# Optimization experiments

Measured on AMD Instinct MI355X. Metric: run time of the kernel, lower is better.

The kernel has to match this reference:

```python
"""Hybrid bidirectional encoder trunk (2 layers) applied to two request groups with shared weights.

Per layer (sandwich RMSNorm around every sub-layer, post-norm output added to the residual):
  1. half-step SwiGLU FFN (macaron, residual weight 1/2)
  2. parallel token mixers on one normalised input, from ONE combined input projection:
     A) Conformer convolution module (GLU -> centred depthwise conv w=31 -> LayerNorm -> swish -> pointwise)
     B) bidirectional multi-scale retention (chunkwise recurrent, forward + backward scans with separate decays)
     branches merged by per-channel sigmoid gates computed from the input, then one output projection
  3. cross-attention (4 heads) into 256 memory tokens
  4. half-step SwiGLU FFN (macaron, residual weight 1/2)

Inputs:  x_prompt (BATCH, SEQ, D_MODEL), x_sample (DEC_BATCH, DEC_SEQ, D_MODEL),
         mem_prompt (BATCH, 256, D_MODEL), mem_sample (DEC_BATCH, 256, D_MODEL), weights stacked over DEPTH.
Outputs: (y_prompt (BATCH, SEQ, D_MODEL), y_sample (DEC_BATCH, DEC_SEQ, D_MODEL)).
"""
import jax, jax.numpy as jnp
from jax import lax

D_MODEL = 1024
BATCH = 8
SEQ = 4096
DEPTH = 2
DEC_BATCH = 1
DEC_SEQ = 16384

N_MEM = 256
D_FF = 2816
CONV_DIM = 512
CONV_WIDTH = 31
RET_HEADS = 8
RET_HEAD_DIM = 64
RET_DIM = RET_HEADS * RET_HEAD_DIM
RET_CHUNK = 128
XATTN_HEADS = 4
XATTN_HEAD_DIM = D_MODEL // XATTN_HEADS
ROPE_BASE = 10000.0
NORM_EPS = 1e-6
N_NORMS = 8
IN_COLS = 2 * CONV_DIM + 4 * RET_DIM + 2 * D_MODEL


def rmsnorm(x, g):
    xf = x.astype(jnp.float32)
    y = xf * lax.rsqrt(jnp.mean(xf * xf, axis=-1, keepdims=True) + NORM_EPS)
    return (y * g.astype(jnp.float32)).astype(x.dtype)


def swiglu_ffn(h, w_gu, w_down):
    gate, up = jnp.split(h @ w_gu, 2, axis=-1)
    return (jax.nn.silu(gate) * up) @ w_down


def rotary(x):
    s, dh = x.shape[1], x.shape[-1]
    half = dh // 2
    inv_freq = ROPE_BASE ** (-jnp.arange(half, dtype=jnp.float32) / half)
    ang = jnp.arange(s, dtype=jnp.float32)[:, None] * inv_freq[None, :]
    cos = jnp.cos(ang)[None, :, None, :]
    sin = jnp.sin(ang)[None, :, None, :]
    xf = x.astype(jnp.float32)
    x1, x2 = xf[..., :half], xf[..., half:]
    return jnp.concatenate([x1 * cos - x2 * sin, x1 * sin + x2 * cos], axis=-1)


def retention_direction(q, k, v, decay_param, include_diag):
    b, s, h, dh = q.shape
    c = RET_CHUNK
    n = s // c
    qc = q.reshape(b, n, c, h, dh)
    kc = k.reshape(b, n, c, h, dh)
    vc = v.reshape(b, n, c, h, dh)
    log_gamma = -jnp.exp(decay_param.astype(jnp.float32))
    pos = jnp.arange(c, dtype=jnp.float32)
    rel = pos[:, None] - pos[None, :]
    mask = (rel >= 0) if include_diag else (rel > 0)
    intra_decay = jnp.where(mask[None], jnp.exp(log_gamma[:, None, None] * jnp.where(mask, rel, 0.0)[None]), 0.0)
    scores = jnp.einsum('bnihd,bnjhd->bnhij', qc, kc) * intra_decay[None, None]
    intra = jnp.einsum('bnhij,bnjhd->bnihd', scores, vc)
    k_dec = jnp.exp(log_gamma[None, :] * (c - 1.0 - pos)[:, None])
    chunk_kv = jnp.einsum('bnjhd,bnjhe->nbhde', kc * k_dec[None, None, :, :, None], vc)
    chunk_decay = jnp.exp(log_gamma * c)[None, :, None, None]

    def step(state, kv):
        return state * chunk_decay + kv, state

    _, prev = lax.scan(step, jnp.zeros((b, h, dh, dh), jnp.float32), chunk_kv)
    q_dec = jnp.exp(log_gamma[None, :] * (pos + 1.0)[:, None])
    cross = jnp.einsum('bnihd,nbhde->bnihe', qc * q_dec[None, None, :, :, None], prev)
    return (intra + cross).reshape(b, s, h, dh)


def retention_branch(q, k, v, g, decay_fwd, decay_bwd, gn_g, w_out):
    b, s, _ = q.shape
    shp = (b, s, RET_HEADS, RET_HEAD_DIM)
    qr = rotary(q.reshape(shp))
    kr = rotary(k.reshape(shp)) * (RET_HEAD_DIM ** -0.5)
    vf = v.reshape(shp).astype(jnp.float32)
    fwd = retention_direction(qr, kr, vf, decay_fwd, True)
    bwd = jnp.flip(retention_direction(jnp.flip(qr, 1), jnp.flip(kr, 1), jnp.flip(vf, 1), decay_bwd, False), 1)
    y = fwd + bwd
    mu = jnp.mean(y, axis=-1, keepdims=True)
    var = jnp.mean(jnp.square(y - mu), axis=-1, keepdims=True)
    y = (y - mu) * lax.rsqrt(var + NORM_EPS) * gn_g.astype(jnp.float32).reshape(RET_HEADS, RET_HEAD_DIM)
    y = y.reshape(b, s, RET_DIM).astype(q.dtype)
    return (jax.nn.silu(g) * y) @ w_out


def conformer_conv_branch(a, dw_w, dw_b, ln_g, ln_b, w_pw):
    val, gate = jnp.split(a, 2, axis=-1)
    u = val * jax.nn.sigmoid(gate)
    pad = CONV_WIDTH // 2
    u = lax.conv_general_dilated(u, dw_w[:, None, :].astype(u.dtype), window_strides=(1,), padding=[(pad, pad)],
                                 dimension_numbers=('NWC', 'WIO', 'NWC'), feature_group_count=CONV_DIM) + dw_b
    uf = u.astype(jnp.float32)
    mu = jnp.mean(uf, axis=-1, keepdims=True)
    var = jnp.mean(jnp.square(uf - mu), axis=-1, keepdims=True)
    uf = (uf - mu) * lax.rsqrt(var + NORM_EPS) * ln_g.astype(jnp.float32) + ln_b.astype(jnp.float32)
    return jax.nn.silu(uf).astype(a.dtype) @ w_pw


def memory_cross_attention(h, mem, mem_g, w_q, w_kv, w_o):
    b, s, _ = h.shape
    m = mem.shape[1]
    q = (h @ w_q).reshape(b, s, XATTN_HEADS, XATTN_HEAD_DIM)
    kv = (rmsnorm(mem, mem_g) @ w_kv).reshape(b, m, 2, XATTN_HEADS, XATTN_HEAD_DIM)
    k, v = kv[:, :, 0], kv[:, :, 1]
    logits = jnp.einsum('bshd,bmhd->bhsm', q.astype(jnp.float32), k.astype(jnp.float32)) * (XATTN_HEAD_DIM ** -0.5)
    p = jax.nn.softmax(logits, axis=-1).astype(v.dtype)
    o = jnp.einsum('bhsm,bmhd->bshd', p, v).reshape(b, s, D_MODEL)
    return o @ w_o


def trunk(x, mem, norm_g, ffn1_w_gu, ffn1_w_down, w_in, conv_dw_w, conv_dw_b, conv_ln_g, conv_ln_b, conv_w_pw,
          ret_decay_fwd, ret_decay_bwd, ret_gn_g, ret_w_out, gate_b, w_mix_out, mem_norm_g,
          xattn_w_q, xattn_w_kv, xattn_w_o, ffn2_w_gu, ffn2_w_down):
    splits = [2 * CONV_DIM, 2 * CONV_DIM + RET_DIM, 2 * CONV_DIM + 2 * RET_DIM,
              2 * CONV_DIM + 3 * RET_DIM, 2 * CONV_DIM + 4 * RET_DIM]
    for l in range(DEPTH):
        f = swiglu_ffn(rmsnorm(x, norm_g[l, 0]), ffn1_w_gu[l], ffn1_w_down[l])
        x = x + 0.5 * rmsnorm(f, norm_g[l, 1])
        h = rmsnorm(x, norm_g[l, 2])
        proj = h @ w_in[l]
        conv_in, q, k, v, g, gate_logits = jnp.split(proj, splits, axis=-1)
        conv_out = conformer_conv_branch(conv_in, conv_dw_w[l], conv_dw_b[l], conv_ln_g[l], conv_ln_b[l], conv_w_pw[l])
        ret_out = retention_branch(q, k, v, g, ret_decay_fwd[l], ret_decay_bwd[l], ret_gn_g[l], ret_w_out[l])
        gate_conv, gate_ret = jnp.split(jax.nn.sigmoid(gate_logits + gate_b[l]), 2, axis=-1)
        mixed = (gate_conv * conv_out + gate_ret * ret_out) @ w_mix_out[l]
        x = x + rmsnorm(mixed, norm_g[l, 3])
        a = memory_cross_attention(rmsnorm(x, norm_g[l, 4]), mem, mem_norm_g[l], xattn_w_q[l], xattn_w_kv[l], xattn_w_o[l])
        x = x + rmsnorm(a, norm_g[l, 5])
        f = swiglu_ffn(rmsnorm(x, norm_g[l, 6]), ffn2_w_gu[l], ffn2_w_down[l])
        x = x + 0.5 * rmsnorm(f, norm_g[l, 7])
    return x


def setup_inputs(seed: int = 0) -> dict:
    key = jax.random.key(seed)
    ks = jax.random.split(key, 32)

    def w(k, shape, fan_in):
        return jax.random.normal(k, shape, jnp.float32) * (fan_in ** -0.5)

    def gain(k, shape):
        return 1.0 + 0.05 * jax.random.normal(k, shape, jnp.float32)

    def small(k, shape):
        return 0.02 * jax.random.normal(k, shape, jnp.float32)

    decay_base = jnp.log(-jnp.log1p(-(2.0 ** (-5.0 - jnp.arange(RET_HEADS, dtype=jnp.float32)))))
    return {
        'x_prompt': jax.random.normal(ks[0], (BATCH, SEQ, D_MODEL), jnp.float32),
        'x_sample': jax.random.normal(ks[1], (DEC_BATCH, DEC_SEQ, D_MODEL), jnp.float32),
        'mem_prompt': jax.random.normal(ks[2], (BATCH, N_MEM, D_MODEL), jnp.float32),
        'mem_sample': jax.random.normal(ks[3], (DEC_BATCH, N_MEM, D_MODEL), jnp.float32),
        'norm_g': gain(ks[4], (DEPTH, N_NORMS, D_MODEL)),
        'ffn1_w_gu': w(ks[5], (DEPTH, D_MODEL, 2 * D_FF), D_MODEL),
        'ffn1_w_down': w(ks[6], (DEPTH, D_FF, D_MODEL), D_FF),
        'w_in': w(ks[7], (DEPTH, D_MODEL, IN_COLS), D_MODEL),
        'conv_dw_w': w(ks[8], (DEPTH, CONV_WIDTH, CONV_DIM), CONV_WIDTH),
        'conv_dw_b': small(ks[9], (DEPTH, CONV_DIM)),
        'conv_ln_g': gain(ks[10], (DEPTH, CONV_DIM)),
        'conv_ln_b': small(ks[11], (DEPTH, CONV_DIM)),
        'conv_w_pw': w(ks[12], (DEPTH, CONV_DIM, D_MODEL), CONV_DIM),
        'ret_decay_fwd': decay_base[None, :] + 0.1 * jax.random.normal(ks[13], (DEPTH, RET_HEADS), jnp.float32),
        'ret_decay_bwd': decay_base[None, :] + 0.1 * jax.random.normal(ks[14], (DEPTH, RET_HEADS), jnp.float32),
        'ret_gn_g': gain(ks[15], (DEPTH, RET_DIM)),
        'ret_w_out': w(ks[16], (DEPTH, RET_DIM, D_MODEL), RET_DIM),
        'gate_b': small(ks[17], (DEPTH, 2 * D_MODEL)),
        'w_mix_out': w(ks[18], (DEPTH, D_MODEL, D_MODEL), D_MODEL),
        'mem_norm_g': gain(ks[19], (DEPTH, D_MODEL)),
        'xattn_w_q': w(ks[20], (DEPTH, D_MODEL, D_MODEL), D_MODEL),
        'xattn_w_kv': w(ks[21], (DEPTH, D_MODEL, 2 * D_MODEL), D_MODEL),
        'xattn_w_o': w(ks[22], (DEPTH, D_MODEL, D_MODEL), D_MODEL),
        'ffn2_w_gu': w(ks[23], (DEPTH, D_MODEL, 2 * D_FF), D_MODEL),
        'ffn2_w_down': w(ks[24], (DEPTH, D_FF, D_MODEL), D_FF),
    }


def reference(x_prompt, x_sample, mem_prompt, mem_sample, norm_g, ffn1_w_gu, ffn1_w_down, w_in,
              conv_dw_w, conv_dw_b, conv_ln_g, conv_ln_b, conv_w_pw, ret_decay_fwd, ret_decay_bwd,
              ret_gn_g, ret_w_out, gate_b, w_mix_out, mem_norm_g, xattn_w_q, xattn_w_kv, xattn_w_o,
              ffn2_w_gu, ffn2_w_down):
    y_prompt = trunk(x_prompt, mem_prompt, norm_g, ffn1_w_gu, ffn1_w_down, w_in, conv_dw_w, conv_dw_b,
                     conv_ln_g, conv_ln_b, conv_w_pw, ret_decay_fwd, ret_decay_bwd, ret_gn_g, ret_w_out,
                     gate_b, w_mix_out, mem_norm_g, xattn_w_q, xattn_w_kv, xattn_w_o, ffn2_w_gu, ffn2_w_down)
    y_sample = trunk(x_sample, mem_sample, norm_g, ffn1_w_gu, ffn1_w_down, w_in, conv_dw_w, conv_dw_b,
                     conv_ln_g, conv_ln_b, conv_w_pw, ret_decay_fwd, ret_decay_bwd, ret_gn_g, ret_w_out,
                     gate_b, w_mix_out, mem_norm_g, xattn_w_q, xattn_w_kv, xattn_w_o, ffn2_w_gu, ffn2_w_down)
    return (y_prompt, y_sample)
```

## Files before the change

kernel.hip:

```cpp
#include <hip/hip_runtime.h>
#include <hip/hip_bf16.h>
#include <hip/hip_cooperative_groups.h>
#include <cstdio>
#include <cmath>
namespace cg = cooperative_groups;

#ifndef PROBE
#define PROBE 0
#endif
#ifndef SINGLE_LAUNCH
#define SINGLE_LAUNCH 1
#endif

#define DEV __device__ __forceinline__
typedef unsigned short bf16_t;
typedef short bf16x8 __attribute__((ext_vector_type(8)));
typedef short bf16x4 __attribute__((ext_vector_type(4)));
typedef float f32x4 __attribute__((ext_vector_type(4)));
typedef unsigned u32x4 __attribute__((ext_vector_type(4)));
typedef unsigned u32x2 __attribute__((ext_vector_type(2)));

constexpr int TG = 16384;
constexpr int NGRP = 3;
constexpr int PC = 5120;
constexpr int C_Q = 1024, C_K = 1536, C_V = 2048, C_G = 2560, C_GC = 3072, C_GR = 4096;
constexpr int NTHREADS = 512;
constexpr int LDS_BYTES = 131072 + 16;

constexpr size_t O_GU1 = 0, O_D1 = 5767168, O_IN = 8650752, O_PW = 13893632, O_RO = 14417920, O_MIX = 14942208,
                 O_Q = 15990784, O_KV = 17039360, O_O = 19136512, O_GU2 = 20185088, O_D2 = 25952256, WL = 28835840;
constexpr size_t WS_WT = 0;
constexpr size_t WS_ROT = WS_WT + 2 * WL * 2;
constexpr size_t WS_MEMN = WS_ROT + (size_t)16384 * 32 * 8;
constexpr size_t WS_KMEM = WS_MEMN + (size_t)2 * 2304 * 1024 * 2;
constexpr size_t WS_VMEMT = WS_KMEM + (size_t)2 * 2304 * 1024 * 2;
constexpr size_t WS_H = WS_VMEMT + (size_t)2 * 2304 * 1024 * 2;
constexpr size_t WS_HID = WS_H + (size_t)TG * 1024 * 2;
constexpr size_t WS_KVST = WS_HID;
constexpr size_t WS_PREV = WS_HID + 33554432;
constexpr size_t WS_MIXB = WS_HID + 50331648;
constexpr size_t WS_PROJ = WS_HID + (size_t)TG * 2816 * 2;
constexpr size_t WS_F = WS_PROJ;
constexpr size_t WS_QB = WS_PROJ + 67108864;
constexpr size_t WS_OB = WS_PROJ + 100663296;
constexpr size_t WS_CV = WS_PROJ + (size_t)TG * PC * 2;
constexpr size_t WS_RT = WS_CV + (size_t)TG * 512 * 2;
constexpr size_t WS_BAR = WS_RT + (size_t)TG * 512 * 2;
constexpr size_t WS_END = WS_BAR + 16384;

struct Params {
    const float* in[25];
    float* out;
    unsigned char* ws;
    float inv_freq[32];
    int ph_begin, ph_end;
};

extern __shared__ __attribute__((aligned(16))) unsigned char g_lds[];

DEV unsigned cvt_pk_bf16(float lo, float hi) { unsigned r; asm("v_cvt_pk_bf16_f32 %0, %1, %2" : "=v"(r) : "v"(lo), "v"(hi)); return r; }
DEV bf16_t f2bf(float v) { return (bf16_t)(cvt_pk_bf16(v, 0.f) & 0xffffu); }
DEV float bf2f(bf16_t v) { return __uint_as_float((unsigned)v << 16); }
DEV float bflo(unsigned v) { return __uint_as_float(v << 16); }
DEV float bfhi(unsigned v) { return __uint_as_float(v & 0xffff0000u); }
DEV float sigmoidf_(float x) { return __builtin_amdgcn_rcpf(1.f + __expf(-x)); }
DEV float siluf_(float x) { return x * __builtin_amdgcn_rcpf(1.f + __expf(-x)); }
DEV float wave_sum(float v) {
#pragma unroll
    for (int o = 32; o > 0; o >>= 1) v += __shfl_xor(v, o);
    return v;
}

DEV int launder_v(int v) { asm volatile("" : "+v"(v)); return v; }
DEV int launder_s(int v) { asm volatile("" : "+s"(v)); return v; }
#define TIDX launder_v((int)threadIdx.x)
#define BIDX launder_s((int)blockIdx.x)
constexpr int BM = 256, BK = 64, HALF = 128, HT = HALF * BK, NXCD = 8, WGM = 8;
DEV int lds_byte(int r, int c) {
    int st = (r >> 4) * 2 + (c >> 5), rr = r & 15, cc = c & 31, ob = rr * 64 + cc * 2;
    return st * 1024 + (ob ^ (((ob >> 9) & 1) << 5));
}
DEV void stage_rc(int b, int& R, int& C) {
    int st = b / 1024, sb = b % 1024, swz = sb ^ (((sb >> 9) & 1) << 5);
    R = (st >> 1) * 16 + swz / 64; C = (st & 1) * 32 + (swz % 64) / 2;
}

#define LAS __attribute__((address_space(3)))
enum { EPI_F32 = 0, EPI_BF16 = 1, EPI_SWIGLU = 2, EPI_PROJ = 3, EPI_MIX = 4, EPI_KV = 5 };

struct GemmDesc {
    const bf16_t* A; const bf16_t* Bt; int M, N, K, epi;
    void* out;
    const bf16_t* A2; const bf16_t* Bt2; int K2;
    const bf16_t* proj;
    const float* gate_b;
    bf16_t* out2;
    size_t bt_layer_stride;
};

template <int EPI> DEV void gemm_phase(const GemmDesc& g) {
    LAS unsigned char* lds = (LAS unsigned char*)g_lds;
    const int tid = TIDX, wid = __builtin_amdgcn_readfirstlane(tid >> 6), lane = tid & 63, wr = wid >> 2, wc = wid & 3, fr = lane & 15, fq = lane >> 4;
    const int K = g.K, nt = K / BK;
    const int nM = g.M / BM, nN = g.N / BM, nwg = nM * nN, G = gridDim.x, cblk = BIDX;
    const bool dual = (EPI == EPI_MIX);
    unsigned voff[2];
#pragma unroll
    for (int i = 0; i < 2; ++i) { int R, C; stage_rc(tid * 16 + i * 8192, R, C); voff[i] = (unsigned)(R * K + C) * 2u; }
    const size_t kstep = (size_t)(BK * 2), hstep = (size_t)HALF * K * 2, tstep = 2 * hstep;
    const unsigned ldsw = (unsigned)wid * 1024u;
    const int aoff = lds_byte(wr * 64 + fr, fq * 8), boff = lds_byte(wc * 32 + fr, fq * 8);
#define PG_SA(b, h) (((b) * 2 + (h)) * (HT * 2))
#define PG_SB(b, h) ((4 + (b) * 2 + (h)) * (HT * 2))
#define PG_STAGE(bufoff, gbase) do { _Pragma("unroll") for (int _i = 0; _i < 2; ++_i) \
        __builtin_amdgcn_global_load_lds((const unsigned*)((const char*)(gbase) + voff[_i]), (LAS unsigned*)(lds + (bufoff) + ldsw + _i * 8192), 16, 0, 0); } while (0)
#define PG_LDA(dst, b, h) do { _Pragma("unroll") for (int m = 0; m < 4; ++m) _Pragma("unroll") for (int k = 0; k < 2; ++k) dst[m][k] = *(const LAS bf16x8*)(lds + PG_SA(b, h) + aoff + m * 2048 + k * 1024); } while (0)
#define PG_LDB(dst, b, h) do { _Pragma("unroll") for (int n = 0; n < 2; ++n) _Pragma("unroll") for (int k = 0; k < 2; ++k) dst[n][k] = *(const LAS bf16x8*)(lds + PG_SB(b, h) + boff + n * 2048 + k * 1024); } while (0)
#define PG_MMA(ai, bj, Af, Bf) do { __builtin_amdgcn_s_setprio(1); _Pragma("unroll") for (int m = 0; m < 4; ++m) _Pragma("unroll") for (int n = 0; n < 2; ++n) _Pragma("unroll") for (int k = 0; k < 2; ++k) \
        acc[ai][bj][m][n] = __builtin_amdgcn_mfma_f32_16x16x32_bf16(Bf[n][k], Af[m][k], acc[ai][bj][m][n], 0, 0, 0); __builtin_amdgcn_s_setprio(0); } while (0)
#define PG_WAIT_V(n) asm volatile("s_waitcnt vmcnt(" #n ")" ::: "memory")
#define PG_WAIT_L(n) asm volatile("s_waitcnt lgkmcnt(" #n ")" ::: "memory")
#define PG_BAR __builtin_amdgcn_s_barrier()
#define PG_SCHED __builtin_amdgcn_sched_barrier(0)
#define PG_NEXT(i, pm_, pn_, seg_, ok_) do { const int _ti = dual ? ((i) >> 1) : (i); seg_ = dual ? ((i) & 1) : 0; const int _L = _ti * G + cblk; ok_ = _L < nwg; \
        if (ok_) { int wgid = _L; { const int q = nwg / NXCD, r = nwg % NXCD, xcd = wgid % NXCD, off = wgid / NXCD; wgid = (xcd < r ? xcd * (q + 1) : r * (q + 1) + (xcd - r) * q) + off; } \
          const int nig = WGM * nN, gid = wgid / nig, fm = gid * WGM, gsz = (nM - fm) < WGM ? (nM - fm) : WGM; pm_ = fm + ((wgid % nig) % gsz); pn_ = (wgid % nig) / gsz; } } while (0)
#define PG_ABASE(pm_, seg_) ((const char*)((seg_) ? g.A2 : g.A) + (size_t)(pm_) * tstep)
#define PG_BBASE(pm_, pn_, seg_) ((const char*)((seg_) ? g.Bt2 : g.Bt) + ((EPI == EPI_KV && (pm_) >= 9) ? g.bt_layer_stride * 2 : (size_t)0) + (size_t)(pn_) * tstep)
    int pm = 0, pn = 0, seg = 0, npm = 0, npn = 0, nseg = 0, ui = 0; bool ok;
    PG_NEXT(0, pm, pn, seg, ok);
    if (!ok) return;
    f32x4 acc[2][2][4][2];
#pragma unroll
    for (int a = 0; a < 2; ++a)
#pragma unroll
        for (int b = 0; b < 2; ++b)
#pragma unroll
            for (int m = 0; m < 4; ++m)
#pragma unroll
                for (int n = 0; n < 2; ++n) acc[a][b][m][n] = (f32x4){0.f, 0.f, 0.f, 0.f};
    bf16x8 At[4][2], B0[2][2], B1[2][2];
    const char* cA = PG_ABASE(pm, seg); const char* cB = PG_BBASE(pm, pn, seg);
    asm volatile("s_waitcnt vmcnt(0) lgkmcnt(0)" ::: "memory"); PG_BAR; PG_SCHED;
    PG_STAGE(PG_SB(0, 0), cB); PG_STAGE(PG_SA(0, 0), cA); PG_STAGE(PG_SB(0, 1), cB + hstep); PG_STAGE(PG_SA(0, 1), cA + hstep);
    if (wr == 1) PG_BAR;
    PG_WAIT_V(4); PG_BAR;
    PG_STAGE(PG_SB(1, 0), cB + kstep); PG_STAGE(PG_SA(1, 0), cA + kstep); PG_STAGE(PG_SB(1, 1), cB + hstep + kstep);
    PG_WAIT_V(6); PG_BAR;
    for (;;) {
        bool has_next; PG_NEXT(ui + 1, npm, npn, nseg, has_next);
        const char* nA = has_next ? PG_ABASE(npm, nseg) : cA; const char* nB = has_next ? PG_BBASE(npm, npn, nseg) : cB;
        for (int t = 0; t < nt; t += 2) {
            const bool last = (t == nt - 2);
            const char* a1 = cA + (size_t)(t + 1) * kstep;
            const char* a2 = last ? nA : cA + (size_t)(t + 2) * kstep; const char* b2 = last ? nB : cB + (size_t)(t + 2) * kstep;
            const char* a3 = a2 + kstep; const char* b3 = b2 + kstep;
            PG_LDB(B0, 0, 0); PG_SCHED; PG_LDA(At, 0, 0); PG_STAGE(PG_SA(1, 1), a1 + hstep);
            PG_WAIT_L(8); PG_BAR; PG_WAIT_L(0); PG_MMA(0, 0, At, B0); PG_BAR; PG_SCHED;
            PG_LDB(B1, 0, 1); PG_STAGE(PG_SB(0, 0), b2);
            PG_BAR; PG_WAIT_L(0); PG_MMA(0, 1, At, B1); PG_BAR;
            PG_LDA(At, 0, 1); PG_STAGE(PG_SA(0, 0), a2);
            PG_BAR; PG_WAIT_L(0); PG_MMA(1, 0, At, B0); PG_BAR; PG_SCHED;
            PG_STAGE(PG_SB(0, 1), b2 + hstep);
            PG_WAIT_V(6); PG_BAR; PG_MMA(1, 1, At, B1); PG_BAR;
            PG_LDB(B0, 1, 0); PG_SCHED; PG_LDA(At, 1, 0); PG_STAGE(PG_SA(0, 1), a2 + hstep);
            PG_WAIT_L(8); PG_BAR; PG_WAIT_L(0); PG_MMA(0, 0, At, B0); PG_BAR; PG_SCHED;
            PG_LDB(B1, 1, 1); PG_STAGE(PG_SB(1, 0), b3);
            PG_BAR; PG_WAIT_L(0); PG_MMA(0, 1, At, B1); PG_BAR;
            PG_LDA(At, 1, 1); PG_STAGE(PG_SA(1, 0), a3);
            PG_BAR; PG_WAIT_L(0); PG_MMA(1, 0, At, B0); PG_BAR; PG_SCHED;
            PG_STAGE(PG_SB(1, 1), b3 + hstep);
            PG_WAIT_V(6); PG_BAR; PG_MMA(1, 1, At, B1); PG_BAR;
        }
        const int brow = pm * BM, bcol = pn * BM;
        const int r0 = brow + wr * 64 + fr, c0 = bcol + wc * 32 + fq * 4;
        if (EPI == EPI_MIX) {
          if (seg == 0) {
#pragma unroll
            for (int ai = 0; ai < 2; ++ai)
#pragma unroll
                for (int m = 0; m < 4; ++m) {
                    const bf16_t* pr = g.proj + (size_t)(r0 + ai * 128 + m * 16) * PC + c0;
#pragma unroll
                    for (int bj = 0; bj < 2; ++bj)
#pragma unroll
                        for (int n = 0; n < 2; ++n) {
                            const u32x2 gc = *(const u32x2*)(pr + C_GC + bj * 128 + n * 16), gr = *(const u32x2*)(pr + C_GR + bj * 128 + n * 16);
                            f32x4 v = acc[ai][bj][m][n];
                            v[0] *= bflo(gc[0]) * __builtin_amdgcn_rcpf(bflo(gr[0])); v[1] *= bfhi(gc[0]) * __builtin_amdgcn_rcpf(bfhi(gr[0]));
                            v[2] *= bflo(gc[1]) * __builtin_amdgcn_rcpf(bflo(gr[1])); v[3] *= bfhi(gc[1]) * __builtin_amdgcn_rcpf(bfhi(gr[1]));
                            acc[ai][bj][m][n] = v;
                        }
                }
          } else {
#pragma unroll
            for (int ai = 0; ai < 2; ++ai)
#pragma unroll
                for (int m = 0; m < 4; ++m) {
                    const size_t row = (size_t)(r0 + ai * 128 + m * 16);
                    const bf16_t* pr = g.proj + row * PC + c0;
                    bf16_t* o = (bf16_t*)g.out + row * 1024 + c0;
#pragma unroll
                    for (int bj = 0; bj < 2; ++bj)
#pragma unroll
                        for (int n = 0; n < 2; ++n) {
                            const u32x2 gr = *(const u32x2*)(pr + C_GR + bj * 128 + n * 16);
                            const f32x4 v = acc[ai][bj][m][n];
                            u32x2 w; w[0] = cvt_pk_bf16(v[0] * bflo(gr[0]), v[1] * bfhi(gr[0])); w[1] = cvt_pk_bf16(v[2] * bflo(gr[1]), v[3] * bfhi(gr[1]));
                            *(u32x2*)(o + bj * 128 + n * 16) = w;
                        }
                }
          }
        } else if (EPI == EPI_F32) {
#pragma unroll
            for (int ai = 0; ai < 2; ++ai)
#pragma unroll
                for (int m = 0; m < 4; ++m) {
                    float* o = (float*)g.out + (size_t)(r0 + ai * 128 + m * 16) * g.N + c0;
#pragma unroll
                    for (int bj = 0; bj < 2; ++bj)
#pragma unroll
                        for (int n = 0; n < 2; ++n) *(f32x4*)(o + bj * 128 + n * 16) = acc[ai][bj][m][n];
                }
        } else if (EPI == EPI_BF16 || EPI == EPI_PROJ) {
            const bool sg = (EPI == EPI_PROJ) && (bcol >= C_GC);
#pragma unroll
            for (int ai = 0; ai < 2; ++ai)
#pragma unroll
                for (int m = 0; m < 4; ++m) {
// ... 16 lines not shown
            const int hc0 = (bcol >> 1) + wc * 32 + fq * 4;
#pragma unroll
            for (int ai = 0; ai < 2; ++ai)
#pragma unroll
                for (int m = 0; m < 4; ++m) {
                    bf16_t* o = (bf16_t*)g.out + (size_t)(r0 + ai * 128 + m * 16) * (g.N >> 1) + hc0;
#pragma unroll
                    for (int n = 0; n < 2; ++n) {
                        const f32x4 ga = acc[ai][0][m][n], up = acc[ai][1][m][n];
                        u32x2 w; w[0] = cvt_pk_bf16(siluf_(ga[0]) * up[0], siluf_(ga[1]) * up[1]); w[1] = cvt_pk_bf16(siluf_(ga[2]) * up[2], siluf_(ga[3]) * up[3]);
                        *(u32x2*)(o + n * 16) = w;
                    }
                }
        } else {
#pragma unroll
            for (int ai = 0; ai < 2; ++ai)
#pragma unroll
                for (int m = 0; m < 4; ++m) {
                    const int row = r0 + ai * 128 + m * 16;
#pragma unroll
                    for (int bj = 0; bj < 2; ++bj)
#pragma unroll
                        for (int n = 0; n < 2; ++n) {
                            const f32x4 v = acc[ai][bj][m][n];
                            const int col = c0 + bj * 128 + n * 16;
                            if (bcol < 1024) {
                                u32x2 w; w[0] = cvt_pk_bf16(v[0], v[1]); w[1] = cvt_pk_bf16(v[2], v[3]);
                                *(u32x2*)((bf16_t*)g.out + (size_t)row * 1024 + col) = w;
                            } else {
                                const int hh = (col - 1024) >> 8, d = (col - 1024) & 255, lb = row >> 8, mm = row & 255;
                                bf16_t* o = g.out2 + ((size_t)(lb * 4 + hh) * 256 + d) * 256 + mm;
#pragma unroll
                                for (int j = 0; j < 4; ++j) o[j * 256] = f2bf(v[j]);
                            }
                        }
                }
        }
        if (!has_next) break;
        if (!(dual && seg == 0)) {
#pragma unroll
            for (int a = 0; a < 2; ++a)
#pragma unroll
                for (int b = 0; b < 2; ++b)
#pragma unroll
                    for (int m = 0; m < 4; ++m)
#pragma unroll
                        for (int n = 0; n < 2; ++n) acc[a][b][m][n] = (f32x4){0.f, 0.f, 0.f, 0.f};
        }
        pm = npm; pn = npn; seg = nseg; cA = nA; cB = nB; ++ui;
    }
    PG_WAIT_V(0);
    if (wr == 0) PG_BAR;
    PG_BAR;
#undef PG_SA
#undef PG_SB
#undef PG_STAGE
#undef PG_LDA
#undef PG_LDB
#undef PG_MMA
#undef PG_NEXT
#undef PG_ABASE
#undef PG_BBASE
}

DEV void transpose_mat(const float* __restrict__ src, const int K, const int N, bf16_t* __restrict__ dst, const int perm, const float scale) {
    float* tile = (float*)g_lds;
    const int nkt = K / 64, ntile = nkt * (N / 64), tid = TIDX, bid = BIDX;
    for (int t = bid; t < ntile; t += gridDim.x) {
        const int rt = t / nkt, kt = t - rt * nkt, rho0 = rt * 64;
        const int cbase = perm ? (((rho0 & 255) >> 7) * 2816 + (rho0 >> 8) * 128 + (rho0 & 127)) : rho0;
        __syncthreads();
#pragma unroll
        for (int i = 0; i < 8; ++i) { const int kk = (tid >> 6) + 8 * i, cc = tid & 63; tile[kk * 65 + cc] = src[(size_t)(kt * 64 + kk) * N + cbase + cc]; }
        __syncthreads();
#pragma unroll
        for (int i = 0; i < 4; ++i) {
            const int rr = (tid >> 5) + 16 * i, k2 = (tid & 31) * 2;
            *(unsigned*)(dst + (size_t)(rho0 + rr) * K + kt * 64 + k2) = cvt_pk_bf16(tile[k2 * 65 + rr] * scale, tile[(k2 + 1) * 65 + rr] * scale);
        }
    }
}

DEV void setup_phase(const Params& p) {
    bf16_t* wt = (bf16_t*)(p.ws + WS_WT);
    for (int l = 0; l < 2; ++l) {
        bf16_t* w = wt + (size_t)l * WL;
        transpose_mat(p.in[5] + (size_t)l * 1024 * 5632, 1024, 5632, w + O_GU1, 1, 1.f);
        transpose_mat(p.in[6] + (size_t)l * 2816 * 1024, 2816, 1024, w + O_D1, 0, 1.f);
        transpose_mat(p.in[7] + (size_t)l * 1024 * 5120, 1024, 5120, w + O_IN, 0, 1.f);
        transpose_mat(p.in[12] + (size_t)l * 512 * 1024, 512, 1024, w + O_PW, 0, 1.f);
        transpose_mat(p.in[16] + (size_t)l * 512 * 1024, 512, 1024, w + O_RO, 0, 1.f);
        transpose_mat(p.in[18] + (size_t)l * 1024 * 1024, 1024, 1024, w + O_MIX, 0, 1.f);
        transpose_mat(p.in[20] + (size_t)l * 1024 * 1024, 1024, 1024, w + O_Q, 0, 0.0625f);
        transpose_mat(p.in[21] + (size_t)l * 1024 * 2048, 1024, 2048, w + O_KV, 0, 1.f);
        transpose_mat(p.in[22] + (size_t)l * 1024 * 1024, 1024, 1024, w + O_O, 0, 1.f);
        transpose_mat(p.in[23] + (size_t)l * 1024 * 5632, 1024, 5632, w + O_GU2, 1, 1.f);
        transpose_mat(p.in[24] + (size_t)l * 2816 * 1024, 2816, 1024, w + O_D2, 0, 1.f);
    }
    float2* rot = (float2*)(p.ws + WS_ROT);
    const int tid0 = TIDX, bid0 = BIDX;
    for (int idx = bid0 * NTHREADS + tid0; idx < 16384 * 32; idx += gridDim.x * NTHREADS) {
        const int pos = idx >> 5, i = idx & 31;
        const float ang = (float)pos * p.inv_freq[i];
        double rev = (double)ang * 0.15915494309189535;
        rev -= floor(rev);
        const float fr = (float)rev;
// ... 400 lines not shown
DEV unsigned xb_ld(unsigned* p)              { return __hip_atomic_load(p, __ATOMIC_RELAXED, __HIP_MEMORY_SCOPE_AGENT); }
DEV unsigned xb_add(unsigned* p, unsigned v) { return __hip_atomic_fetch_add(p, v, __ATOMIC_RELAXED, __HIP_MEMORY_SCOPE_AGENT); }
DEV unsigned xb_xcc_id() { return (unsigned)__builtin_amdgcn_s_getreg((3 << 11) | 20) & 0xFu; }
#define XB_SPIN(cond, bar) do { unsigned _sp = 0; while (cond) { __builtin_amdgcn_s_sleep(1); \
    if ((++_sp & 255u) == 0u) { if (xb_ld(&(bar)[XB_TMO])) break; if (_sp > XB_SPIN_CAP) { atomicAdd(&(bar)[XB_TMO], 1u); break; } } } } while (0)
struct XcdBarrier { unsigned* bar; unsigned x; volatile LAS unsigned* st; };
DEV XcdBarrier xcd_barrier_post(unsigned* bar, volatile LAS unsigned* st) {
    XcdBarrier b; b.bar = bar; b.x = xb_xcc_id(); b.st = st;
    if (threadIdx.x == 0) (void)xb_add(&bar[XB_XCNT(b.x)], 1u);
    return b;
}
DEV void xcd_barrier_complete(unsigned* bar, unsigned x, unsigned& nloc, unsigned& nx) {
    const unsigned G = gridDim.x * gridDim.y * gridDim.z;
    unsigned sum, cnt, mine, sp = 0u;
    for (;;) {
        sum = 0u; cnt = 0u; mine = 0u;
#pragma unroll
        for (unsigned j = 0; j < 16; ++j) { const unsigned c = xb_ld(&bar[XB_XCNT(j)]); sum += c; cnt += (c > 0u) ? 1u : 0u; mine = (j == x) ? c : mine; }
        if (sum == G) break;
        __builtin_amdgcn_s_sleep(1);
        if ((++sp & 255u) == 0u) { if (xb_ld(&bar[XB_TMO])) break; if (sp > XB_SPIN_CAP) { atomicAdd(&bar[XB_TMO], 1u); break; } }
    }
    nloc = mine > 0u ? mine : 1u; nx = cnt > 0u ? cnt : 1u;
}
DEV void xcd_barrier(const XcdBarrier& b) {
    asm volatile("s_waitcnt vmcnt(0)" ::: "memory");
    __syncthreads();
    if (threadIdx.x == 0) {
        unsigned* bar = b.bar;
        __builtin_amdgcn_s_waitcnt(0);
        unsigned nloc = b.st[0], nx = b.st[1];
        if (nloc == 0u) { xcd_barrier_complete(bar, b.x, nloc, nx); b.st[0] = nloc; b.st[1] = nx; }
        const unsigned old = xb_add(&bar[XB_XSUB(b.x)], 1u);
        const unsigned gen = old / nloc;
        if (old + 1u == (gen + 1u) * nloc) {
            __builtin_amdgcn_fence(__ATOMIC_RELEASE, "agent");
            asm volatile("s_waitcnt vmcnt(0)" ::: "memory");
            const unsigned og = xb_add(&bar[XB_TOP], 1u);
            const unsigned tg = og / nx;
            if (og + 1u == (tg + 1u) * nx) xb_add(&bar[XB_TOPGEN], 1u);
            else XB_SPIN(xb_ld(&bar[XB_TOPGEN]) == tg, bar);
            __builtin_amdgcn_fence(__ATOMIC_ACQUIRE, "agent");
            xb_add(&bar[XB_XGEN(b.x)], 1u);
            asm volatile("s_waitcnt vmcnt(0)" ::: "memory");
        } else {
            XB_SPIN(xb_ld(&bar[XB_XGEN(b.x)]) == gen, bar);
            __builtin_amdgcn_fence(__ATOMIC_ACQUIRE, "agent");
            asm volatile("s_waitcnt vmcnt(0)" ::: "memory");
        }
    }
    __syncthreads();
}

constexpr int PH_PER_GROUP = 35, N_PHASES = 2 + NGRP * PH_PER_GROUP;

DEV void run_phase(const Params& p, const int ph) {
    unsigned char* ws = p.ws;
#ifndef DIS_SETUP
    if (ph == 0) { setup_phase(p); return; }
#endif
    bf16_t* H = (bf16_t*)(ws + WS_H); bf16_t* HID = (bf16_t*)(ws + WS_HID); bf16_t* PROJ = (bf16_t*)(ws + WS_PROJ);
    float* F = (float*)(ws + WS_F); bf16_t* MIXB = (bf16_t*)(ws + WS_MIXB); bf16_t* QB = (bf16_t*)(ws + WS_QB); bf16_t* OB = (bf16_t*)(ws + WS_OB);
    bf16_t* CV = (bf16_t*)(ws + WS_CV); bf16_t* RT = (bf16_t*)(ws + WS_RT);
    float* KVST = (float*)(ws + WS_KVST); bf16_t* PREV = (bf16_t*)(ws + WS_PREV);
    const float2* rot = (const float2*)(ws + WS_ROT);
    GemmDesc gd{};
    int kind = 0;
    int g = 0, l = 0, s = 0;
    if (ph == 1) {
        gd.A = (const bf16_t*)(ws + WS_MEMN); gd.Bt = (const bf16_t*)(ws + WS_WT) + O_KV; gd.M = 2 * 2304; gd.N = 2048; gd.K = 1024; gd.epi = EPI_KV;
        gd.out = ws + WS_KMEM; gd.out2 = (bf16_t*)(ws + WS_VMEMT); gd.bt_layer_stride = WL;
    } else {
        const int idx = ph - 2; g = idx / PH_PER_GROUP; const int r = idx - g * PH_PER_GROUP;
        if (r < 18) { l = 0; s = r; } else { l = 1; s = r - 17; }
    }
    const int S = (g < 2) ? 4096 : 16384;
    const bf16_t* W = (const bf16_t*)(ws + WS_WT) + (size_t)l * WL;
    const float* ng = p.in[4] + (size_t)l * 8 * 1024;
    const float* xin = (g < 2) ? p.in[0] + (size_t)g * TG * 1024 : p.in[1];
    float* X = p.out + (size_t)g * TG * 1024;
    const float* rw_src = X; const float* rw_F = nullptr; float rw_scale = 1.f; const float* rw_gpost = nullptr; const float* rw_gnext = nullptr;
    if (ph >= 2) {
        switch (s) {
        case 0: kind = 1; rw_src = xin; rw_gnext = ng + 0 * 1024; break;
        case 1: gd.A = H; gd.Bt = W + O_GU1; gd.M = TG; gd.N = 5632; gd.K = 1024; gd.epi = EPI_SWIGLU; gd.out = HID; break;
        case 2: gd.A = HID; gd.Bt = W + O_D1; gd.M = TG; gd.N = 1024; gd.K = 2816; gd.epi = EPI_F32; gd.out = F; break;
        case 3: kind = 1; rw_F = F; rw_scale = 0.5f; rw_gpost = ng + 1 * 1024; rw_gnext = ng + 2 * 1024; break;
        case 4: gd.A = H; gd.Bt = W + O_IN; gd.M = TG; gd.N = PC; gd.K = 1024; gd.epi = EPI_PROJ; gd.out = PROJ; gd.gate_b = p.in[17] + (size_t)l * 2048; break;
        case 5: kind = 2; break;
        case 6: kind = 3; break;
        case 7: kind = 4; break;
        case 8: gd.A = CV; gd.Bt = W + O_PW; gd.M = TG; gd.N = 1024; gd.K = 512; gd.epi = EPI_MIX; gd.out = MIXB; gd.A2 = RT; gd.Bt2 = W + O_RO; gd.K2 = 512; gd.proj = PROJ; break;
        case 9: gd.A = MIXB; gd.Bt = W + O_MIX; gd.M = TG; gd.N = 1024; gd.K = 1024; gd.epi = EPI_F32; gd.out = F; break;
        case 10: kind = 1; rw_F = F; rw_scale = 1.f; rw_gpost = ng + 3 * 1024; rw_gnext = ng + 4 * 1024; break;
        case 11: gd.A = H; gd.Bt = W + O_Q; gd.M = TG; gd.N = 1024; gd.K = 1024; gd.epi = EPI_BF16; gd.out = QB; break;
        case 12: kind = 5; break;
        case 13: gd.A = OB; gd.Bt = W + O_O; gd.M = TG; gd.N = 1024; gd.K = 1024; gd.epi = EPI_F32; gd.out = F; break;
        case 14: kind = 1; rw_F = F; rw_scale = 1.f; rw_gpost = ng + 5 * 1024; rw_gnext = ng + 6 * 1024; break;
        case 15: gd.A = H; gd.Bt = W + O_GU2; gd.M = TG; gd.N = 5632; gd.K = 1024; gd.epi = EPI_SWIGLU; gd.out = HID; break;
        case 16: gd.A = HID; gd.Bt = W + O_D2; gd.M = TG; gd.N = 1024; gd.K = 2816; gd.epi = EPI_F32; gd.out = F; break;
        default: kind = 1; rw_F = F; rw_scale = 0.5f; rw_gpost = ng + 7 * 1024; rw_gnext = (l == 0) ? p.in[4] + (size_t)8 * 1024 : nullptr; break;
        }
    }
    if (kind == 0) {
#ifndef DIS_GEMM
        switch (gd.epi) {
        case EPI_F32: gemm_phase<EPI_F32>(gd); break;
        case EPI_BF16: gemm_phase<EPI_BF16>(gd); break;
        case EPI_SWIGLU: gemm_phase<EPI_SWIGLU>(gd); break;
        case EPI_PROJ: gemm_phase<EPI_PROJ>(gd); break;
        case EPI_MIX: gemm_phase<EPI_MIX>(gd); break;
        default: gemm_phase<EPI_KV>(gd); break;
        }
#endif
    }
    else if (kind == 1) {
#if PROBE == 5
        rowwise_phase(rw_src, (float*)HID, rw_F, rw_scale, rw_gpost, rw_gnext, H);
#endif
        rowwise_phase(rw_src, X, rw_F, rw_scale, rw_gpost, rw_gnext, H);
    }
#ifndef DIS_REST
    else if (kind == 2) {
#if PROBE == 3
        for (int rep = 0; rep < 2; ++rep)
#endif
        conv_phase(PROJ, CV, p.in[8] + (size_t)l * 31 * 512, p.in[9] + l * 512, p.in[10] + l * 512, p.in[11] + l * 512, S);
#if PROBE == 4
        for (int rep = 0; rep < 2; ++rep)
#endif
        r1_phase(PROJ, rot, KVST, p.in[13] + l * 8, p.in[14] + l * 8, S);
    } else if (kind == 3) r2_phase(KVST, PREV, p.in[13] + l * 8, p.in[14] + l * 8, S);
    else if (kind == 4)
#if PROBE == 4
        for (int rep = 0; rep < 2; ++rep)
#endif
        r3_phase(PROJ, rot, PREV, RT, p.in[13] + l * 8, p.in[14] + l * 8, p.in[15] + l * 512, S);
    else {
#if PROBE == 2
        for (int rep = 0; rep < 2; ++rep)
#endif
        attn_phase(QB, (const bf16_t*)(ws + WS_KMEM) + (size_t)l * 2304 * 1024, (const bf16_t*)(ws + WS_VMEMT) + (size_t)l * 2304 * 1024, OB, S, g);
    }
#endif
}

__global__ void __launch_bounds__(NTHREADS) mega(const Params p) {
#if SINGLE_LAUNCH
    volatile LAS unsigned* st = (volatile LAS unsigned*)((LAS unsigned char*)g_lds + 131072);
    if (threadIdx.x == 0) { st[0] = 0u; st[1] = 0u; }
    __syncthreads();
    const XcdBarrier xb = xcd_barrier_post((unsigned*)(p.ws + WS_BAR), st);
#endif
    for (int ph = p.ph_begin; ph < p.ph_end; ++ph) {
        run_phase(p, ph);
#if SINGLE_LAUNCH
        if (ph + 1 < p.ph_end) {
            if (ph == 0) cg::this_grid().sync();
            else {
                xcd_barrier(xb);
#if PROBE == 1
                xcd_barrier(xb); xcd_barrier(xb);
#endif
            }
        }
#endif
    }
}

extern "C" void kernel_launch(void* const* d_in, const int* in_sizes, int n_in, void* d_out, int out_size, void* d_ws, size_t ws_size, hipStream_t stream) {
    static int grid = 0;
    if (grid == 0) {
        if (n_in != 25 || ws_size < WS_END) { fprintf(stderr, "kernel_launch: need 25 inputs and >= %zu bytes of workspace (got %d, %zu)\n", (size_t)WS_END, n_in, ws_size); grid = -1; return; }
        int dev = 0, cus = 0, per_cu = 0;
        hipGetDevice(&dev);
        hipDeviceGetAttribute(&cus, hipDeviceAttributeMultiprocessorCount, dev);
        if (hipFuncSetAttribute((const void*)mega, hipFuncAttributeMaxDynamicSharedMemorySize, LDS_BYTES) != hipSuccess) { fprintf(stderr, "kernel_launch: hipFuncSetAttribute failed\n"); grid = -1; return; }
        hipOccupancyMaxActiveBlocksPerMultiprocessor(&per_cu, (const void*)mega, NTHREADS, LDS_BYTES);
        if (per_cu < 1) per_cu = 1;
        (void)hipGetLastError();
        grid = cus * 1;
    }
    if (grid < 0) return;
    Params p{};
    for (int i = 0; i < 25; ++i) p.in[i] = (const float*)d_in[i];
    p.out = (float*)d_out; p.ws = (unsigned char*)d_ws;
    for (int i = 0; i < 32; ++i) p.inv_freq[i] = (float)pow(10000.0, -(double)i / 32.0);
#if SINGLE_LAUNCH
    p.ph_begin = 0; p.ph_end = N_PHASES;
    hipMemsetAsync((unsigned char*)d_ws + WS_BAR, 0, 16384, stream);
    void* args[] = {&p};
    hipError_t e = hipLaunchCooperativeKernel((const void*)mega, dim3(grid), dim3(NTHREADS), args, LDS_BYTES, stream);
    if (e != hipSuccess) fprintf(stderr, "cooperative launch failed: %s (grid %d)\n", hipGetErrorString(e), grid);
#else
    for (int ph = 0; ph < N_PHASES; ++ph) {
        p.ph_begin = ph; p.ph_end = ph + 1;
        hipLaunchKernelGGL(mega, dim3(grid), dim3(NTHREADS), LDS_BYTES, stream, p);
    }
#endif
}
```

Before: 8.258 ms.

## Fuse residual add and RMSNorms into N=1024 GEMM epilogues via cross-block row reduction

Output-projection GEMMs with N=1024 now compute the sandwich post-norm, the residual update to X and the next pre-norm directly in their epilogue. Because each 256-column tile holds only part of a row, tiles publish partial sums of squares to a global buffer and spin on per-row-block counters before normalising. This removes four separate rowwise phases per layer, along with their grid barriers and the F32 F round trips. In exchange it adds inter-block spin waits inside the GEMM, which assume all four column tiles of a row block are co-resident, and puts extra global traffic in the epilogue.

```diff
diff --git a/kernel.hip b/kernel.hip
--- a/kernel.hip
+++ b/kernel.hip
@@ -46,7 +46,9 @@
 constexpr size_t WS_CV = WS_PROJ + (size_t)TG * PC * 2;
 constexpr size_t WS_RT = WS_CV + (size_t)TG * 512 * 2;
 constexpr size_t WS_BAR = WS_RT + (size_t)TG * 512 * 2;
-constexpr size_t WS_END = WS_BAR + 16384;
+constexpr size_t WS_CNT = WS_BAR + 16384;
+constexpr size_t WS_XBUF = WS_CNT + 32768;
+constexpr size_t WS_END = WS_XBUF + 2 * 262144;
 
 struct Params {
     const float* in[25];
@@ -86,7 +88,7 @@
 }
 
 #define LAS __attribute__((address_space(3)))
-enum { EPI_F32 = 0, EPI_BF16 = 1, EPI_SWIGLU = 2, EPI_PROJ = 3, EPI_MIX = 4, EPI_KV = 5 };
+enum { EPI_F32 = 0, EPI_BF16 = 1, EPI_SWIGLU = 2, EPI_PROJ = 3, EPI_MIX = 4, EPI_KV = 5, EPI_RES = 6 };
 
 struct GemmDesc {
     const bf16_t* A; const bf16_t* Bt; int M, N, K, epi;
@@ -96,6 +98,7 @@
     const float* gate_b;
     bf16_t* out2;
     size_t bt_layer_stride;
+    float* X; const float* gpost; const float* gnext; bf16_t* Hout; float scale; float* xbuf; unsigned* cnt; unsigned expect, skip1;
 };
 
 template <int EPI> DEV void gemm_phase(const GemmDesc& g) {
@@ -174,7 +177,8 @@
         }
         const int brow = pm * BM, bcol = pn * BM;
         const int r0 = brow + wr * 64 + fr, c0 = bcol + wc * 32 + fq * 4;
-        if (EPI == EPI_MIX) {
+        if (EPI == EPI_RES) {
+        } else if (EPI == EPI_MIX) {
           if (seg == 0) {
 #pragma unroll
             for (int ai = 0; ai < 2; ++ai)
@@ -297,6 +301,87 @@
     PG_WAIT_V(0);
     if (wr == 0) PG_BAR;
     PG_BAR;
+    if (EPI == EPI_RES) {
+        LAS float* P = (LAS float*)lds;
+        LAS float* Sr = (LAS float*)(lds + 4096);
+        const int brow = pm * BM, bcol = pn * BM;
+        const int r0 = brow + wr * 64 + fr, c0 = bcol + wc * 32 + fq * 4, lr0 = wr * 64 + fr;
+#pragma unroll 1
+        for (int e = 0; e < 2; ++e) {
+            if (e == 1 && g.gnext == nullptr) break;
+#pragma unroll
+            for (int ai = 0; ai < 2; ++ai)
+#pragma unroll
+                for (int m = 0; m < 4; ++m) {
+                    float q = 0.f;
+#pragma unroll
+                    for (int bj = 0; bj < 2; ++bj)
+#pragma unroll
+                        for (int n = 0; n < 2; ++n) { const f32x4 v = acc[ai][bj][m][n]; q += (v[0] * v[0] + v[1] * v[1]) + (v[2] * v[2] + v[3] * v[3]); }
+                    q += __shfl_xor(q, 16); q += __shfl_xor(q, 32);
+                    if (fq == 0) P[(ai * 128 + lr0 + m * 16) * 4 + wc] = q;
+                }
+            __syncthreads();
+            float* xb = g.xbuf + (size_t)e * 65536 + (size_t)pm * 1024;
+            unsigned* cn = g.cnt + (size_t)e * 4096 + (size_t)pm * 64;
+            if (tid < 256) {
+                const float tot = (P[tid * 4] + P[tid * 4 + 1]) + (P[tid * 4 + 2] + P[tid * 4 + 3]);
+                __hip_atomic_store((unsigned*)xb + tid * 4 + pn, __float_as_uint(tot), __ATOMIC_RELAXED, __HIP_MEMORY_SCOPE_AGENT);
+            }
+            asm volatile("s_waitcnt vmcnt(0)" ::: "memory");
+            __syncthreads();
+            if (tid == 0) {
+                (void)__hip_atomic_fetch_add(cn, 1u, __ATOMIC_RELAXED, __HIP_MEMORY_SCOPE_AGENT);
+                unsigned sp = 0;
+                const unsigned want = g.expect - (unsigned)e * g.skip1;
+                while (__hip_atomic_load(cn, __ATOMIC_RELAXED, __HIP_MEMORY_SCOPE_AGENT) < want) { __builtin_amdgcn_s_sleep(1); if (++sp > (1u << 22)) break; }
+            }
+            __syncthreads();
+            if (tid < 256) {
+                unsigned* xu = (unsigned*)xb + tid * 4;
+                const float t0 = __uint_as_float(__hip_atomic_load(xu + 0, __ATOMIC_RELAXED, __HIP_MEMORY_SCOPE_AGENT)), t1 = __uint_as_float(__hip_atomic_load(xu + 1, __ATOMIC_RELAXED, __HIP_MEMORY_SCOPE_AGENT));
+                const float t2 = __uint_as_float(__hip_atomic_load(xu + 2, __ATOMIC_RELAXED, __HIP_MEMORY_SCOPE_AGENT)), t3 = __uint_as_float(__hip_atomic_load(xu + 3, __ATOMIC_RELAXED, __HIP_MEMORY_SCOPE_AGENT));
+                Sr[tid] = 1.0f / sqrtf(((t0 + t1) + (t2 + t3)) * (1.f / 1024.f) + 1e-6f);
+            }
+            __syncthreads();
+            if (e == 0) {
+#pragma unroll
+                for (int ai = 0; ai < 2; ++ai)
+#pragma unroll
+                    for (int m = 0; m < 4; ++m) {
+                        const float r = Sr[ai * 128 + lr0 + m * 16] * g.scale;
+                        float* xr = g.X + (size_t)(r0 + ai * 128 + m * 16) * 1024 + c0;
+#pragma unroll
+                        for (int bj = 0; bj < 2; ++bj)
+#pragma unroll
+                            for (int n = 0; n < 2; ++n) {
+                                const f32x4 x = *(const f32x4*)(xr + bj * 128 + n * 16);
+                                const f32x4 gp = *(const f32x4*)(g.gpost + c0 + bj * 128 + n * 16);
+                                const f32x4 v = x + acc[ai][bj][m][n] * r * gp;
+                                acc[ai][bj][m][n] = v;
+                                *(f32x4*)(xr + bj * 128 + n * 16) = v;
+                            }
+                    }
+            } else {
+#pragma unroll
+                for (int ai = 0; ai < 2; ++ai)
+#pragma unroll
+                    for (int m = 0; m < 4; ++m) {
+                        const float r = Sr[ai * 128 + lr0 + m * 16];
+                        bf16_t* hr = g.Hout + (size_t)(r0 + ai * 128 + m * 16) * 1024 + c0;
+#pragma unroll
+                        for (int bj = 0; bj < 2; ++bj)
+#pragma unroll
+                            for (int n = 0; n < 2; ++n) {
+                                const f32x4 gn = *(const f32x4*)(g.gnext + c0 + bj * 128 + n * 16);
+                                const f32x4 v = acc[ai][bj][m][n] * r * gn;
+                                u32x2 w; w[0] = cvt_pk_bf16(v[0], v[1]); w[1] = cvt_pk_bf16(v[2], v[3]);
+                                *(u32x2*)(hr + bj * 128 + n * 16) = w;
+                            }
+                    }
+            }
+        }
+    }
 #undef PG_SA
 #undef PG_SB
 #undef PG_STAGE
@@ -803,15 +888,13 @@
     __syncthreads();
 }
 
-constexpr int PH_PER_GROUP = 35, N_PHASES = 2 + NGRP * PH_PER_GROUP;
+constexpr int PH_PER_GROUP = 27, N_PHASES = 2 + NGRP * PH_PER_GROUP;
 
 DEV void run_phase(const Params& p, const int ph) {
     unsigned char* ws = p.ws;
-#ifndef DIS_SETUP
     if (ph == 0) { setup_phase(p); return; }
-#endif
     bf16_t* H = (bf16_t*)(ws + WS_H); bf16_t* HID = (bf16_t*)(ws + WS_HID); bf16_t* PROJ = (bf16_t*)(ws + WS_PROJ);
-    float* F = (float*)(ws + WS_F); bf16_t* MIXB = (bf16_t*)(ws + WS_MIXB); bf16_t* QB = (bf16_t*)(ws + WS_QB); bf16_t* OB = (bf16_t*)(ws + WS_OB);
+    bf16_t* MIXB = (bf16_t*)(ws + WS_MIXB); bf16_t* QB = (bf16_t*)(ws + WS_QB); bf16_t* OB = (bf16_t*)(ws + WS_OB);
     bf16_t* CV = (bf16_t*)(ws + WS_CV); bf16_t* RT = (bf16_t*)(ws + WS_RT);
     float* KVST = (float*)(ws + WS_KVST); bf16_t* PREV = (bf16_t*)(ws + WS_PREV);
     const float2* rot = (const float2*)(ws + WS_ROT);
@@ -823,77 +906,51 @@
         gd.out = ws + WS_KMEM; gd.out2 = (bf16_t*)(ws + WS_VMEMT); gd.bt_layer_stride = WL;
     } else {
         const int idx = ph - 2; g = idx / PH_PER_GROUP; const int r = idx - g * PH_PER_GROUP;
-        if (r < 18) { l = 0; s = r; } else { l = 1; s = r - 17; }
+        if (r < 14) { l = 0; s = r; } else { l = 1; s = r - 13; }
     }
     const int S = (g < 2) ? 4096 : 16384;
     const bf16_t* W = (const bf16_t*)(ws + WS_WT) + (size_t)l * WL;
     const float* ng = p.in[4] + (size_t)l * 8 * 1024;
     const float* xin = (g < 2) ? p.in[0] + (size_t)g * TG * 1024 : p.in[1];
     float* X = p.out + (size_t)g * TG * 1024;
-    const float* rw_src = X; const float* rw_F = nullptr; float rw_scale = 1.f; const float* rw_gpost = nullptr; const float* rw_gnext = nullptr;
+    int fk = -1;
     if (ph >= 2) {
+        gd.M = TG; gd.X = X; gd.Hout = H; gd.xbuf = (float*)(ws + WS_XBUF); gd.cnt = (unsigned*)(ws + WS_CNT);
         switch (s) {
-        case 0: kind = 1; rw_src = xin; rw_gnext = ng + 0 * 1024; break;
-        case 1: gd.A = H; gd.Bt = W + O_GU1; gd.M = TG; gd.N = 5632; gd.K = 1024; gd.epi = EPI_SWIGLU; gd.out = HID; break;
-        case 2: gd.A = HID; gd.Bt = W + O_D1; gd.M = TG; gd.N = 1024; gd.K = 2816; gd.epi = EPI_F32; gd.out = F; break;
-        case 3: kind = 1; rw_F = F; rw_scale = 0.5f; rw_gpost = ng + 1 * 1024; rw_gnext = ng + 2 * 1024; break;
-        case 4: gd.A = H; gd.Bt = W + O_IN; gd.M = TG; gd.N = PC; gd.K = 1024; gd.epi = EPI_PROJ; gd.out = PROJ; gd.gate_b = p.in[17] + (size_t)l * 2048; break;
-        case 5: kind = 2; break;
-        case 6: kind = 3; break;
-        case 7: kind = 4; break;
-        case 8: gd.A = CV; gd.Bt = W + O_PW; gd.M = TG; gd.N = 1024; gd.K = 512; gd.epi = EPI_MIX; gd.out = MIXB; gd.A2 = RT; gd.Bt2 = W + O_RO; gd.K2 = 512; gd.proj = PROJ; break;
-        case 9: gd.A = MIXB; gd.Bt = W + O_MIX; gd.M = TG; gd.N = 1024; gd.K = 1024; gd.epi = EPI_F32; gd.out = F; break;
-        case 10: kind = 1; rw_F = F; rw_scale = 1.f; rw_gpost = ng + 3 * 1024; rw_gnext = ng + 4 * 1024; break;
-        case 11: gd.A = H; gd.Bt = W + O_Q; gd.M = TG; gd.N = 1024; gd.K = 1024; gd.epi = EPI_BF16; gd.out = QB; break;
-        case 12: kind = 5; break;
-        case 13: gd.A = OB; gd.Bt = W + O_O; gd.M = TG; gd.N = 1024; gd.K = 1024; gd.epi = EPI_F32; gd.out = F; break;
-        case 14: kind = 1; rw_F = F; rw_scale = 1.f; rw_gpost = ng + 5 * 1024; rw_gnext = ng + 6 * 1024; break;
-        case 15: gd.A = H; gd.Bt = W + O_GU2; gd.M = TG; gd.N = 5632; gd.K = 1024; gd.epi = EPI_SWIGLU; gd.out = HID; break;
-        case 16: gd.A = HID; gd.Bt = W + O_D2; gd.M = TG; gd.N = 1024; gd.K = 2816; gd.epi = EPI_F32; gd.out = F; break;
-        default: kind = 1; rw_F = F; rw_scale = 0.5f; rw_gpost = ng + 7 * 1024; rw_gnext = (l == 0) ? p.in[4] + (size_t)8 * 1024 : nullptr; break;
-        }
+        case 0: kind = 1; break;
+        case 1: gd.A = H; gd.Bt = W + O_GU1; gd.N = 5632; gd.K = 1024; gd.epi = EPI_SWIGLU; gd.out = HID; break;
+        case 2: gd.A = HID; gd.Bt = W + O_D1; gd.N = 1024; gd.K = 2816; gd.epi = EPI_RES; fk = 0; gd.scale = 0.5f; gd.gpost = ng + 1 * 1024; gd.gnext = ng + 2 * 1024; break;
+        case 3: gd.A = H; gd.Bt = W + O_IN; gd.N = PC; gd.K = 1024; gd.epi = EPI_PROJ; gd.out = PROJ; gd.gate_b = p.in[17] + (size_t)l * 2048; break;
+        case 4: kind = 2; break;
+        case 5: kind = 3; break;
+        case 6: kind = 4; break;
+        case 7: gd.A = CV; gd.Bt = W + O_PW; gd.N = 1024; gd.K = 512; gd.epi = EPI_MIX; gd.out = MIXB; gd.A2 = RT; gd.Bt2 = W + O_RO; gd.K2 = 512; gd.proj = PROJ; break;
+        case 8: gd.A = MIXB; gd.Bt = W + O_MIX; gd.N = 1024; gd.K = 1024; gd.epi = EPI_RES; fk = 1; gd.scale = 1.f; gd.gpost = ng + 3 * 1024; gd.gnext = ng + 4 * 1024; break;
+        case 9: gd.A = H; gd.Bt = W + O_Q; gd.N = 1024; gd.K = 1024; gd.epi = EPI_BF16; gd.out = QB; break;
+        case 10: kind = 5; break;
+        case 11: gd.A = OB; gd.Bt = W + O_O; gd.N = 1024; gd.K = 1024; gd.epi = EPI_RES; fk = 2; gd.scale = 1.f; gd.gpost = ng + 5 * 1024; gd.gnext = ng + 6 * 1024; break;
+        case 12: gd.A = H; gd.Bt = W + O_GU2; gd.N = 5632; gd.K = 1024; gd.epi = EPI_SWIGLU; gd.out = HID; break;
+        default: gd.A = HID; gd.Bt = W + O_D2; gd.N = 1024; gd.K = 2816; gd.epi = EPI_RES; fk = 3; gd.scale = 0.5f; gd.gpost = ng + 7 * 1024; gd.gnext = (l == 0) ? p.in[4] + (size_t)8 * 1024 : nullptr; break;
+        }
+        gd.expect = 4u * (unsigned)(g * 8 + l * 4 + fk + 1); gd.skip1 = 4u * (unsigned)g;
     }
     if (kind == 0) {
-#ifndef DIS_GEMM
         switch (gd.epi) {
-        case EPI_F32: gemm_phase<EPI_F32>(gd); break;
+        case EPI_RES: gemm_phase<EPI_RES>(gd); break;
         case EPI_BF16: gemm_phase<EPI_BF16>(gd); break;
         case EPI_SWIGLU: gemm_phase<EPI_SWIGLU>(gd); break;
         case EPI_PROJ: gemm_phase<EPI_PROJ>(gd); break;
         case EPI_MIX: gemm_phase<EPI_MIX>(gd); break;
         default: gemm_phase<EPI_KV>(gd); break;
         }
-#endif
-    }
-    else if (kind == 1) {
-#if PROBE == 5
-        rowwise_phase(rw_src, (float*)HID, rw_F, rw_scale, rw_gpost, rw_gnext, H);
-#endif
-        rowwise_phase(rw_src, X, rw_F, rw_scale, rw_gpost, rw_gnext, H);
-    }
-#ifndef DIS_REST
+    }
+    else if (kind == 1) rowwise_phase(xin, X, nullptr, 1.f, nullptr, ng, H);
     else if (kind == 2) {
-#if PROBE == 3
-        for (int rep = 0; rep < 2; ++rep)
-#endif
         conv_phase(PROJ, CV, p.in[8] + (size_t)l * 31 * 512, p.in[9] + l * 512, p.in[10] + l * 512, p.in[11] + l * 512, S);
-#if PROBE == 4
-        for (int rep = 0; rep < 2; ++rep)
-#endif
         r1_phase(PROJ, rot, KVST, p.in[13] + l * 8, p.in[14] + l * 8, S);
     } else if (kind == 3) r2_phase(KVST, PREV, p.in[13] + l * 8, p.in[14] + l * 8, S);
-    else if (kind == 4)
-#if PROBE == 4
-        for (int rep = 0; rep < 2; ++rep)
-#endif
-        r3_phase(PROJ, rot, PREV, RT, p.in[13] + l * 8, p.in[14] + l * 8, p.in[15] + l * 512, S);
-    else {
-#if PROBE == 2
-        for (int rep = 0; rep < 2; ++rep)
-#endif
-        attn_phase(QB, (const bf16_t*)(ws + WS_KMEM) + (size_t)l * 2304 * 1024, (const bf16_t*)(ws + WS_VMEMT) + (size_t)l * 2304 * 1024, OB, S, g);
-    }
-#endif
+    else if (kind == 4) r3_phase(PROJ, rot, PREV, RT, p.in[13] + l * 8, p.in[14] + l * 8, p.in[15] + l * 512, S);
+    else attn_phase(QB, (const bf16_t*)(ws + WS_KMEM) + (size_t)l * 2304 * 1024, (const bf16_t*)(ws + WS_VMEMT) + (size_t)l * 2304 * 1024, OB, S, g);
 }
 
 __global__ void __launch_bounds__(NTHREADS) mega(const Params p) {
@@ -939,7 +996,7 @@
     for (int i = 0; i < 32; ++i) p.inv_freq[i] = (float)pow(10000.0, -(double)i / 32.0);
 #if SINGLE_LAUNCH
     p.ph_begin = 0; p.ph_end = N_PHASES;
-    hipMemsetAsync((unsigned char*)d_ws + WS_BAR, 0, 16384, stream);
+    hipMemsetAsync((unsigned char*)d_ws + WS_BAR, 0, 16384 + 32768, stream);
     void* args[] = {&p};
     hipError_t e = hipLaunchCooperativeKernel((const void*)mega, dim3(grid), dim3(NTHREADS), args, LDS_BYTES, stream);
     if (e != hipSuccess) fprintf(stderr, "cooperative launch failed: %s (grid %d)\n", hipGetErrorString(e), grid);
```

Measured after the change: 7.853 ms. 1.05x faster.
